# Kernel tuning notes

Hardware: AMD Instinct MI355X
Metric: run time of the kernel (lower is better)

## Reference

```python
"""Two-layer bidirectional hybrid encoder trunk (interleaved token mixers).

Layer i uses token mixer (i mod 2):
  mixer 0: windowed grouped-query attention (+-128 tokens), learned per-head sink logit,
           rotary positions, computed over banded 128-query blocks;
  mixer 1: short gated convolution y = W_out(B * conv3(C * (W_in x))), centred width-3 depthwise conv.
Every layer is followed by a gated MLP whose gate branch passes through a centred depthwise
width-3 convolution over positions before SiLU. Sandwich RMSNorm around every sub-layer.

Inputs:  x (BATCH, SEQ, D_MODEL) float32, positions (SEQ,) int32, plus parameters.
Output:  (BATCH, SEQ, D_MODEL).
"""
import math
import jax, jax.numpy as jnp
from jax import lax

D_MODEL = 1024
BATCH = 16
SEQ = 2048
DEPTH = 2

N_MIXERS = 2
N_HEADS = 16
N_KV_HEADS = 4
HEAD_DIM = 64
GROUP = N_HEADS // N_KV_HEADS
Q_DIM = N_HEADS * HEAD_DIM
KV_DIM = N_KV_HEADS * HEAD_DIM
QKV_DIM = Q_DIM + 2 * KV_DIM
WINDOW = 128
BLOCK = 128
ROPE_THETA = 10000.0
CONV_WIDTH = 3
CONV_DIM = D_MODEL
D_FF = 2816
RMS_EPS = 1e-6
NEG_INF = -1e30
N_ATTN_LAYERS = (DEPTH + 1) // 2
N_CONV_LAYERS = DEPTH // 2


def _rmsnorm(x, g):
    xf = x.astype(jnp.float32)
    y = xf * lax.rsqrt(jnp.mean(xf * xf, axis=-1, keepdims=True) + RMS_EPS)
    return (y * g.astype(jnp.float32)).astype(x.dtype)


def _dwconv3(x, w):
    xp = jnp.pad(x, ((0, 0), (1, 1), (0, 0)))
    return xp[:, :-2] * w[0] + xp[:, 1:-1] * w[1] + xp[:, 2:] * w[2]


def _rope_tables(positions, dtype):
    inv_freq = ROPE_THETA ** (-jnp.arange(0, HEAD_DIM, 2, dtype=jnp.float32) / HEAD_DIM)
    ang = positions.astype(jnp.float32)[:, None] * inv_freq[None, :]
    ang = jnp.concatenate([ang, ang], axis=-1)
    return jnp.cos(ang).astype(dtype), jnp.sin(ang).astype(dtype)


def _rotate_half(x):
    x1, x2 = jnp.split(x, 2, axis=-1)
    return jnp.concatenate([-x2, x1], axis=-1)


def _windowed_gqa(h, w_qkv, sink, w_o, cos, sin):
    B, S, _ = h.shape
    nb = S // BLOCK
    qkv = h @ w_qkv
    q = qkv[..., :Q_DIM].reshape(B, S, N_KV_HEADS, GROUP, HEAD_DIM)
    k = qkv[..., Q_DIM:Q_DIM + KV_DIM].reshape(B, S, N_KV_HEADS, HEAD_DIM)
    v = qkv[..., Q_DIM + KV_DIM:].reshape(B, S, N_KV_HEADS, HEAD_DIM)
    cq, sq = cos[None, :, None, None, :], sin[None, :, None, None, :]
    ck, sk = cos[None, :, None, :], sin[None, :, None, :]
    q = q * cq + _rotate_half(q) * sq
    k = k * ck + _rotate_half(k) * sk

    q_blk = q.reshape(B, nb, BLOCK, N_KV_HEADS, GROUP, HEAD_DIM).transpose(1, 0, 2, 3, 4, 5)

    def band(t):
        tp = jnp.pad(t, ((0, 0), (BLOCK, BLOCK), (0, 0), (0, 0)))
        tp = tp.reshape(B, nb + 2, BLOCK, N_KV_HEADS, HEAD_DIM)
        win = jnp.concatenate([tp[:, 0:nb], tp[:, 1:nb + 1], tp[:, 2:nb + 2]], axis=2)
        return win.transpose(1, 0, 2, 3, 4)

    k_win, v_win = band(k), band(v)
    r = jnp.arange(BLOCK)[:, None]
    t = jnp.arange(3 * BLOCK)[None, :]
    in_band = jnp.abs(t - BLOCK - r) <= WINDOW
    sink_f = sink.astype(jnp.float32).reshape(N_KV_HEADS, GROUP)[None, :, :, None, None]
    scale = 1.0 / math.sqrt(HEAD_DIM)

    def one_block(args):
        blk, qb, kb, vb = args
        k_pos = blk * BLOCK - BLOCK + t
        valid = in_band & (k_pos >= 0) & (k_pos < S)
        s = jnp.einsum('bqngd,bknd->bngqk', qb, kb).astype(jnp.float32) * scale
        s = jnp.where(valid[None, None, None], s, NEG_INF)
        m = jnp.maximum(jnp.max(s, axis=-1, keepdims=True), sink_f)
        p = jnp.exp(s - m)
        denom = jnp.sum(p, axis=-1, keepdims=True) + jnp.exp(sink_f - m)
        p = (p / denom).astype(vb.dtype)
        return jnp.einsum('bngqk,bknd->bqngd', p, vb)

    o = lax.map(one_block, (jnp.arange(nb), q_blk, k_win, v_win))
    o = o.transpose(1, 0, 2, 3, 4, 5).reshape(B, S, Q_DIM)
    return o @ w_o


def _short_conv_mixer(h, w_in, conv_w, w_out):
    bcx = h @ w_in
    b_gate, c_gate, xv = jnp.split(bcx, 3, axis=-1)
    y = b_gate * _dwconv3(c_gate * xv, conv_w)
    return y @ w_out


def _conv_glu_ffn(h, w_gate_up, conv_w, w_down):
    gu = h @ w_gate_up
    g, u = jnp.split(gu, 2, axis=-1)
    return (jax.nn.silu(_dwconv3(g, conv_w)) * u) @ w_down


def setup_inputs(seed: int = 0) -> dict:
    key = jax.random.key(seed)
    ks = jax.random.split(key, 12)
    f32 = jnp.float32

    def dense(k, shape, fan_in):
        return jax.random.normal(k, shape, f32) * fan_in ** -0.5

    return {
        "x": jax.random.normal(ks[0], (BATCH, SEQ, D_MODEL), f32),
        "positions": jnp.arange(SEQ, dtype=jnp.int32),
        "attn_w_qkv": dense(ks[1], (N_ATTN_LAYERS, D_MODEL, QKV_DIM), D_MODEL),
        "attn_sink": 0.5 * jax.random.normal(ks[2], (N_ATTN_LAYERS, N_HEADS), f32),
        "attn_w_o": dense(ks[3], (N_ATTN_LAYERS, Q_DIM, D_MODEL), Q_DIM),
        "conv_w_in": dense(ks[4], (N_CONV_LAYERS, D_MODEL, 3 * CONV_DIM), D_MODEL),
        "conv_w": dense(ks[5], (N_CONV_LAYERS, CONV_WIDTH, CONV_DIM), CONV_WIDTH),
        "conv_w_out": dense(ks[6], (N_CONV_LAYERS, CONV_DIM, D_MODEL), CONV_DIM),
        "norm_gains": 1.0 + 0.05 * jax.random.normal(ks[7], (DEPTH, 4, D_MODEL), f32),
        "ffn_w_gate_up": dense(ks[8], (DEPTH, D_MODEL, 2 * D_FF), D_MODEL),
        "ffn_conv_w": dense(ks[9], (DEPTH, CONV_WIDTH, D_FF), CONV_WIDTH),
        "ffn_w_down": dense(ks[10], (DEPTH, D_FF, D_MODEL), D_FF),
    }


def reference(x, positions, attn_w_qkv, attn_sink, attn_w_o, conv_w_in, conv_w, conv_w_out,
              norm_gains, ffn_w_gate_up, ffn_conv_w, ffn_w_down):
    cos, sin = _rope_tables(positions, x.dtype)
    h = x
    for i in range(DEPTH):
        g_pre_mix, g_post_mix, g_pre_ffn, g_post_ffn = (norm_gains[i, j] for j in range(4))
        hn = _rmsnorm(h, g_pre_mix)
        if i % N_MIXERS == 0:
            a = i // N_MIXERS
            mix = _windowed_gqa(hn, attn_w_qkv[a], attn_sink[a], attn_w_o[a], cos, sin)
        else:
            c = i // N_MIXERS
            mix = _short_conv_mixer(hn, conv_w_in[c], conv_w[c], conv_w_out[c])
        h = h + _rmsnorm(mix, g_post_mix)
        f = _conv_glu_ffn(_rmsnorm(h, g_pre_ffn), ffn_w_gate_up[i], ffn_conv_w[i], ffn_w_down[i])
        h = h + _rmsnorm(f, g_post_ffn)
    return h
```

## Files before the change

### kernel.hip

```cpp
#include <hip/hip_runtime.h>
#include <hip/hip_cooperative_groups.h>
#include <cstdio>
#include <cstdint>
namespace cg = cooperative_groups;
namespace pg8 {
#define PG8_LAS __attribute__((address_space(3)))
typedef unsigned short bf16_t;
typedef short bf16x8 __attribute__((ext_vector_type(8)));
typedef float f32x4 __attribute__((ext_vector_type(4)));
typedef unsigned u32x4 __attribute__((ext_vector_type(4)));
constexpr int BM = 256, BK = 64, HALF = 128, HTB = HALF * BK * 2  , STAGE_BYTES = 8 * HTB, NXCD = 8, WGM = 8;

__host__ __device__ __forceinline__ int lds_byte(int r, int c) { const int st = (r >> 4) * 2 + (c >> 5), rr = r & 15, cc = c & 31, ob = rr * 64 + cc * 2; return st * 1024 + (ob ^ (((ob >> 9) & 1) << 5)); }
__host__ __device__ __forceinline__ void stage_rc(int b, int& R, int& C) { const int st = b / 1024, sb = b % 1024, swz = sb ^ (((sb >> 9) & 1) << 5); R = (st >> 1) * 16 + swz / 64; C = (st & 1) * 32 + (swz % 64) / 2; }
__host__ __device__ __forceinline__ int perm32(int rho) { const int n = rho >> 4, i = rho & 15; return 8 * (i >> 2) + 4 * n + (i & 3); }

typedef unsigned u32x2 __attribute__((ext_vector_type(2)));
struct Unit { int pm, pn, w; };
struct Gemm { const bf16_t* A; const bf16_t* Bt; int M, N, K; const bf16_t* A2; const bf16_t* Bt2; };

struct StaticOrder {
    int nM, nN, nwg, G, c, n2;
    __host__ __device__ void init(int M, int N, int G_, int c_, int n2_ = 0) { nM = M / BM; nN = N / BM; nwg = nM * nN; G = G_; c = c_; n2 = n2_; }
    __host__ __device__ bool next(int i, Unit& u) const {
// ... 79 lines not shown
#pragma unroll
            for (int ai = 0; ai < 2; ++ai)
#pragma unroll
                for (int m = 0; m < 4; ++m) {
                    const int row = row0 + ai * HALF + m * 16, s = row & 2047; const float rr = rs[row];
                    const bf16_t* gp = G + (size_t)row * ldc + col;
                    const u32x4 zc = *(const u32x4*)gp;
                    u32x4 zp = (u32x4){0u, 0u, 0u, 0u}, zn = (u32x4){0u, 0u, 0u, 0u};
                    if (s > 0) zp = *(const u32x4*)(gp - ldc);
                    if (s < 2047) zn = *(const u32x4*)(gp + ldc);
                    f32x4 za = w0a * bf_lo4(zp) + w1a * bf_lo4(zc) + w2a * bf_lo4(zn);
                    f32x4 zb = w0b * bf_hi4(zp) + w1b * bf_hi4(zc) + w2b * bf_hi4(zn);
                    f32x4 oa, ob;
                    if (MODE == 0) { oa = acc[ai][bj][m][0] * za * rr; ob = acc[ai][bj][m][1] * zb * rr; }
                    else {
#pragma unroll
                        for (int e = 0; e < 4; ++e) {
                            oa[e] = za[e] * __builtin_amdgcn_rcpf(1.0f + __builtin_amdgcn_exp2f(za[e] * -1.4426950408889634f)) * acc[ai][bj][m][0][e];
                            ob[e] = zb[e] * __builtin_amdgcn_rcpf(1.0f + __builtin_amdgcn_exp2f(zb[e] * -1.4426950408889634f)) * acc[ai][bj][m][1][e]; }
                    }
                    *(u32x4*)(O + (size_t)row * ldc + col) = pack8(oa, ob);
                    if (m & 1) asm volatile("" ::: "memory");
                }
        }
    }
};

__device__ __forceinline__ float dpp_shr1(float oldv, float src) { return __int_as_float(__builtin_amdgcn_update_dpp(__float_as_int(oldv), __float_as_int(src), 0x111, 0xf, 0xf, false)); }
__device__ __forceinline__ float dpp_shl1(float oldv, float src) { return __int_as_float(__builtin_amdgcn_update_dpp(__float_as_int(oldv), __float_as_int(src), 0x101, 0xf, 0xf, false)); }
__device__ __forceinline__ float dpp_ror1(float src) { return __int_as_float(__builtin_amdgcn_update_dpp(0, __float_as_int(src), 0x121, 0xf, 0xf, false)); }
__device__ __forceinline__ float dpp_ror15(float src) { return __int_as_float(__builtin_amdgcn_update_dpp(0, __float_as_int(src), 0x12F, 0xf, 0xf, false)); }
struct EpiGU {
    static constexpr bool PERM = true, AFTER_DRAIN = false;
    const bf16_t* GH; const float* cw; bf16_t* ACT; PG8_LAS unsigned char* xlds; int ff; const float* rs;
    __device__ __forceinline__ void operator()(f32x4 (&acc)[2][2][4][2], const Unit& u, int wr, int wc, int fr, int fq) const {
        const int colg = 32 * wc + 8 * fq, ch0 = u.pn * HALF + colg, pmod = u.pm & 7;
        { float rr[2][4];
#pragma unroll
            for (int ai = 0; ai < 2; ++ai)
#pragma unroll
                for (int m = 0; m < 4; ++m) rr[ai][m] = rs[u.pm * BM + ai * HALF + wr * 64 + m * 16 + fr];
#pragma unroll
            for (int ai = 0; ai < 2; ++ai)
#pragma unroll
                for (int m = 0; m < 4; ++m)
#pragma unroll
                    for (int bj = 0; bj < 2; ++bj)
#pragma unroll
                        for (int n = 0; n < 2; ++n) acc[ai][bj][m][n] = acc[ai][bj][m][n] * rr[ai][m]; }
        u32x4 topv = (u32x4){0u, 0u, 0u, 0u}, botv = (u32x4){0u, 0u, 0u, 0u}; float rtop = 0.f, rbot = 0.f;
        if (wr == 0 && fr == 0 && pmod != 0) { topv = *(const u32x4*)(GH + (size_t)(2 * u.pm) * (2 * ff) + u.pn * BM + colg); rtop = rs[u.pm * BM - 1]; }
        if (wr == 1 && fr == 15 && pmod != 7) { botv = *(const u32x4*)(GH + (size_t)(2 * (u.pm + 1) + 1) * (2 * ff) + u.pn * BM + colg); rbot = rs[u.pm * BM + BM]; }
        PG8_LAS float* XF = (PG8_LAS float*)xlds; PG8_LAS float* XL = XF + 4 * HALF;
        if (fr == 0) {
#pragma unroll
            for (int ai = 0; ai < 2; ++ai)
#pragma unroll
                for (int n = 0; n < 2; ++n) *(PG8_LAS f32x4*)(XF + (2 * ai + wr) * HALF + colg + 4 * n) = acc[ai][0][0][n];
        }
        if (fr == 15) {
#pragma unroll
            for (int ai = 0; ai < 2; ++ai)
#pragma unroll
                for (int n = 0; n < 2; ++n) *(PG8_LAS f32x4*)(XL + (2 * ai + wr) * HALF + colg + 4 * n) = acc[ai][0][3][n];
        }
        asm volatile("s_waitcnt lgkmcnt(0)" ::: "memory"); __builtin_amdgcn_s_barrier(); asm volatile("" ::: "memory");
#pragma unroll
        for (int ai = 0; ai < 2; ++ai) {
            const int k = 2 * ai + wr;
            f32x4 pr[2], nx[2];
#pragma unroll
            for (int n = 0; n < 2; ++n) {
                pr[n] = (k == 0) ? (n == 0 ? bf_lo4(topv) : bf_hi4(topv)) * rtop : *(const PG8_LAS f32x4*)(XL + (k - 1) * HALF + colg + 4 * n);
                nx[n] = (k == 3) ? (n == 0 ? bf_lo4(botv) : bf_hi4(botv)) * rbot : *(const PG8_LAS f32x4*)(XF + ((k + 1) & 3) * HALF + colg + 4 * n);
            }
#pragma unroll
            for (int n = 0; n < 2; ++n) {
                const f32x4 w0 = *(const f32x4*)(cw + ch0 + 4 * n), w1 = *(const f32x4*)(cw + ff + ch0 + 4 * n), w2 = *(const f32x4*)(cw + 2 * ff + ch0 + 4 * n);
#pragma unroll
                for (int m = 0; m < 4; ++m) {
                    f32x4 o;
#pragma unroll
                    for (int e = 0; e < 4; ++e) {
                        const float g = acc[ai][0][m][n][e];
                        const float oldp = (m == 0) ? pr[n][e] : dpp_ror1(acc[ai][0][m > 0 ? m - 1 : 0][n][e]);
                        const float oldn = (m == 3) ? nx[n][e] : dpp_ror15(acc[ai][0][m < 3 ? m + 1 : 3][n][e]);
                        const float P = dpp_shr1(oldp, g), N = dpp_shl1(oldn, g);
                        const float z = w0[e] * P + w1[e] * g + w2[e] * N;
                        o[e] = z * __builtin_amdgcn_rcpf(1.0f + __builtin_amdgcn_exp2f(z * -1.4426950408889634f)) * acc[ai][1][m][n][e];
                    }
                    u32x2 w; w.x = cvt_pk_bf16(o[0], o[1]); w.y = cvt_pk_bf16(o[2], o[3]);
                    *(u32x2*)(ACT + (size_t)(u.pm * BM + ai * HALF + wr * 64 + m * 16 + fr) * ff + ch0 + 4 * n) = w;
                }
            }
        }
    }
};

template <class Epi, class Sched, bool ALIGN_EPI = false, bool SP2 = false>
__device__ __forceinline__ void gemm_phase(PG8_LAS unsigned char* lds, const Gemm g, const Sched& S, const Epi& E) {
    int tid_ = threadIdx.x; asm volatile("" : "+v"(tid_));
    const int tid = tid_, wid = __builtin_amdgcn_readfirstlane(tid >> 6), lane = tid & 63, wr = wid >> 2, wc = wid & 3, fr = lane & 15, fq = lane >> 4;
    const int K = g.K, nt = K / BK;
    unsigned voffA[2], voffB[2];
#pragma unroll
    for (int i = 0; i < 2; ++i) { int R, C; stage_rc(tid * 16 + i * 8192, R, C); const int Rb = Epi::PERM ? ((R & ~31) + perm32(R & 31)) : R;
        voffA[i] = (unsigned)(R * K + C) * 2u; voffB[i] = (unsigned)(Rb * K + C) * 2u; }
    const size_t kstep = (size_t)(BK * 2);
    const size_t hstep = (size_t)HALF * K * 2;
    const size_t tstep = 2 * hstep;
    const unsigned ldsw = (unsigned)wid * 1024u;
    const int aoff = lds_byte(wr * 64 + fr, fq * 8), boff = lds_byte(wc * 32 + fr, fq * 8);
#define PG8_SA(b, h) (((b) * 2 + (h)) * HTB)
#define PG8_SB(b, h) ((4 + (b) * 2 + (h)) * HTB)
#define PG8_STAGE(bufoff, gbase, voff) do { _Pragma("unroll") for (int _i = 0; _i < 2; ++_i) \
        __builtin_amdgcn_global_load_lds((const unsigned*)((const char*)(gbase) + (voff)[_i]), (PG8_LAS unsigned*)(lds + (bufoff) + ldsw + _i * 8192), 16, 0, 0); } while (0)
#define PG8_LDA(dst, b, h) do { _Pragma("unroll") for (int m = 0; m < 4; ++m) _Pragma("unroll") for (int k = 0; k < 2; ++k) dst[m][k] = *(const PG8_LAS bf16x8*)(lds + PG8_SA(b, h) + aoff + m * 2048 + k * 1024); } while (0)
#define PG8_LDB(dst, b, h) do { _Pragma("unroll") for (int n = 0; n < 2; ++n) _Pragma("unroll") for (int k = 0; k < 2; ++k) dst[n][k] = *(const PG8_LAS bf16x8*)(lds + PG8_SB(b, h) + boff + n * 2048 + k * 1024); } while (0)
#define PG8_MMA(ai, bj, At, Bt) do { __builtin_amdgcn_s_setprio(1); _Pragma("unroll") for (int m = 0; m < 4; ++m) _Pragma("unroll") for (int n = 0; n < 2; ++n) _Pragma("unroll") for (int k = 0; k < 2; ++k) \
        acc[ai][bj][m][n] = __builtin_amdgcn_mfma_f32_16x16x32_bf16(Bt[n][k], At[m][k], acc[ai][bj][m][n], 0, 0, 0); __builtin_amdgcn_s_setprio(0); } while (0)
#define PG8_WAIT_V(n) asm volatile("s_waitcnt vmcnt(" #n ")" ::: "memory")
#define PG8_WAIT_L(n) asm volatile("s_waitcnt lgkmcnt(" #n ")" ::: "memory")
#define PG8_BAR __builtin_amdgcn_s_barrier()
// ... 79 lines not shown
    PG8_WAIT_V(0);
    if constexpr (!ALIGN_EPI) { if (wr == 0) PG8_BAR; }
    PG8_BAR;
    if constexpr (Epi::AFTER_DRAIN) { E.fused(acc, cur, wr, wc, fr, fq, lds, wid, lane); S.done(cur); }
#undef PG8_SA
#undef PG8_SB
#undef PG8_STAGE
#undef PG8_LDA
#undef PG8_LDB
#undef PG8_MMA
#undef PG8_WAIT_V
#undef PG8_WAIT_L
#undef PG8_BAR
#undef PG8_SCHED
}
}

constexpr int BATCH = 16, SEQ = 2048, DM = 1024, MTOK = BATCH * SEQ, NQKV = 1536, FF = 2816, NH = 16, NKV = 4, HD = 64;
constexpr float RMS_EPS = 1e-6f, LOG2E = 1.4426950408889634f;
constexpr int NWAVES = 8;
#define LAS __attribute__((address_space(3)))
typedef unsigned short bf16;
typedef float f32x4 __attribute__((ext_vector_type(4)));
typedef float f32x16 __attribute__((ext_vector_type(16)));
typedef unsigned u32x4 __attribute__((ext_vector_type(4)));
typedef unsigned u32x2 __attribute__((ext_vector_type(2)));
typedef short bf16x8 __attribute__((ext_vector_type(8)));

constexpr size_t MiB = 1u << 20;
constexpr size_t WS_WQKV = 0, WS_WO = 3 * MiB, WS_WIN = 5 * MiB, WS_WOUT = 11 * MiB, WS_WGU = 13 * MiB  , WS_WD = 35 * MiB  ;
constexpr size_t WS_ROPE = 46 * MiB;
constexpr size_t WS_CTL = 46 * MiB + 768 * 1024;
constexpr size_t WS_RS = 46 * MiB + 832 * 1024;
constexpr size_t WS_XNB = 47 * MiB;
constexpr size_t WS_GH = 48 * MiB;
constexpr size_t WS_XN = 52 * MiB;
constexpr size_t WS_Y = 116 * MiB;
constexpr size_t WS_ACT = 180 * MiB;
constexpr size_t WS_Q = 180 * MiB, WS_K = 244 * MiB, WS_VT = 260 * MiB;
constexpr size_t WS_P = 180 * MiB, WS_Y2 = 244 * MiB;
constexpr size_t WS_END = 356 * MiB;

constexpr int LDS_BYTES = 147456, LDS_BARST = 131072 + 64, LDS_XCH = 131072 + 1024;
constexpr int BAR_WORDS = 3456;

__device__ __forceinline__ unsigned f2bf(float f) { unsigned u = __builtin_bit_cast(unsigned, f); return (u + 0x7fffu + ((u >> 16) & 1u)) >> 16; }
__device__ __forceinline__ unsigned pk2(float lo, float hi) { return f2bf(lo) | (f2bf(hi) << 16); }
__device__ __forceinline__ float wave_sum(float v) {
#pragma unroll
    for (int o = 1; o < 64; o <<= 1) v += __shfl_xor(v, o);
    return v;
}

#define RLX_AGENT __ATOMIC_RELAXED, __HIP_MEMORY_SCOPE_AGENT
#define XB_TMO      128
#define XB_XCNT(j)  (256  + 64 * (j))
#define XB_XSUB(j)  (1280 + 64 * (j))
#define XB_XGEN(j)  (2304 + 64 * (j))
#define XB_TOP      3328
#define XB_TOPGEN   3392
#define XCD_BAR_WORDS 3456
#define XB_SPIN_CAP (1u << 18)

__device__ __forceinline__ unsigned xb_ld(unsigned* p)              { return __hip_atomic_load(p, __ATOMIC_RELAXED, __HIP_MEMORY_SCOPE_AGENT); }
__device__ __forceinline__ unsigned xb_add(unsigned* p, unsigned v) { return __hip_atomic_fetch_add(p, v, __ATOMIC_RELAXED, __HIP_MEMORY_SCOPE_AGENT); }
__device__ __forceinline__ unsigned xb_xcc_id() { return (unsigned)__builtin_amdgcn_s_getreg((3 << 11) | 20) & 0xFu; }
#define XB_SPIN(cond, bar) do { unsigned _sp = 0; while (cond) { __builtin_amdgcn_s_sleep(1); \
    if ((++_sp & 255u) == 0u) { if (xb_ld(&(bar)[XB_TMO])) break; if (_sp > XB_SPIN_CAP) { atomicAdd(&(bar)[XB_TMO], 1u); break; } } } } while (0)

struct XcdBarrier {
    unsigned* bar; unsigned x;
    volatile LAS unsigned* st;
};

// ... 113 lines not shown
                    mrun[qt] += dl; lrun[qt] *= alpha;
#pragma unroll
                    for (int r = 0; r < 16; ++r) { s[qt][r] -= dl; o[qt][0][r] *= alpha; o[qt][1][r] *= alpha; }
                }
                float ls = 0.f;
#pragma unroll
                for (int r = 0; r < 16; ++r) { const float p = __builtin_amdgcn_exp2f(s[qt][r]); s[qt][r] = p; ls += p; }
                lrun[qt] += ls;
                u32x4 p0, p1;
                p0.x = pg8::cvt_pk_bf16(s[qt][0], s[qt][1]); p0.y = pg8::cvt_pk_bf16(s[qt][2], s[qt][3]); p0.z = pg8::cvt_pk_bf16(s[qt][4], s[qt][5]); p0.w = pg8::cvt_pk_bf16(s[qt][6], s[qt][7]);
                p1.x = pg8::cvt_pk_bf16(s[qt][8], s[qt][9]); p1.y = pg8::cvt_pk_bf16(s[qt][10], s[qt][11]); p1.z = pg8::cvt_pk_bf16(s[qt][12], s[qt][13]); p1.w = pg8::cvt_pk_bf16(s[qt][14], s[qt][15]);
                const bf16x8 pf0 = __builtin_bit_cast(bf16x8, p0), pf1 = __builtin_bit_cast(bf16x8, p1);
#pragma unroll
                for (int dt = 0; dt < 2; ++dt) { o[qt][dt] = MFMA32(vf[dt][0], pf0, o[qt][dt]); o[qt][dt] = MFMA32(vf[dt][1], pf1, o[qt][dt]); }
            }
        }
#pragma unroll
        for (int qt = 0; qt < 2; ++qt) {
            const float lt = lrun[qt] + __shfl_xor(lrun[qt], 32) + __builtin_amdgcn_exp2f(sink2 - mrun[qt]);
            const float inv = 1.0f / lt;
            bf16* orow = O + (qrow0 + qt * 32 + i32) * 1024 + h * 64 + 4 * hi;
#pragma unroll
            for (int dt = 0; dt < 2; ++dt)
#pragma unroll
                for (int r4 = 0; r4 < 4; ++r4) { u32x2 w; w.x = pg8::cvt_pk_bf16(o[qt][dt][4 * r4] * inv, o[qt][dt][4 * r4 + 1] * inv); w.y = pg8::cvt_pk_bf16(o[qt][dt][4 * r4 + 2] * inv, o[qt][dt][4 * r4 + 3] * inv);
                    *(u32x2*)(orow + dt * 32 + 8 * r4) = w; }
        }
        __syncthreads();
    }
}
}

template <bool FIRST, bool LAST>
__device__ __forceinline__ void seam_pass(const float* xin, bf16* hb, const bf16* y, const float* gpost, float* outp, float* rs, bf16* xnb) {
    int tid_ = threadIdx.x; asm volatile("" : "+v"(tid_)); const int lane = tid_ & 63, wave = __builtin_amdgcn_readfirstlane(tid_ >> 6);
    const int gw = blockIdx.x * NWAVES + wave, NGW = gridDim.x * NWAVES;
    f32x4 g[4];
#pragma unroll
    for (int j = 0; j < 4; ++j) g[j] = *(const f32x4*)(gpost + 4 * lane + 256 * j);
    for (int row0 = 2 * gw; row0 < MTOK; row0 += 2 * NGW) {
        f32x4 yv[2][4], hv[2][4];
#pragma unroll
        for (int q = 0; q < 2; ++q) { const size_t off = (size_t)(row0 + q) * DM + 4 * lane;
#pragma unroll
            for (int j = 0; j < 4; ++j) { const u32x2 w = *(const u32x2*)(y + off + 256 * j);
                yv[q][j] = (f32x4){__uint_as_float(w.x << 16), __uint_as_float(w.x & 0xffff0000u), __uint_as_float(w.y << 16), __uint_as_float(w.y & 0xffff0000u)};
                if (FIRST) hv[q][j] = *(const f32x4*)(xin + off + 256 * j);
                else { const u32x2 hw = *(const u32x2*)(hb + off + 256 * j);
                    hv[q][j] = (f32x4){__uint_as_float(hw.x << 16), __uint_as_float(hw.x & 0xffff0000u), __uint_as_float(hw.y << 16), __uint_as_float(hw.y & 0xffff0000u)}; } } }
#pragma unroll
        for (int q = 0; q < 2; ++q) { const int row = row0 + q; const size_t off = (size_t)row * DM + 4 * lane;
            float ss = 0.f;
#pragma unroll
            for (int j = 0; j < 4; ++j) ss += (yv[q][j][0] * yv[q][j][0] + yv[q][j][1] * yv[q][j][1]) + (yv[q][j][2] * yv[q][j][2] + yv[q][j][3] * yv[q][j][3]);
            const float a = 1.0f / sqrtf(wave_sum(ss) * (1.0f / DM) + RMS_EPS);
            float s2 = 0.f;
#pragma unroll
            for (int j = 0; j < 4; ++j) { const f32x4 hn = hv[q][j] + (yv[q][j] * a) * g[j];
                if (LAST) *(f32x4*)(outp + off + 256 * j) = hn;
                else { u32x2 w; w.x = pk2(hn[0], hn[1]); w.y = pk2(hn[2], hn[3]); *(u32x2*)(hb + off + 256 * j) = w;
                    s2 += (hn[0] * hn[0] + hn[1] * hn[1]) + (hn[2] * hn[2] + hn[3] * hn[3]);
                    const int rl = row & 255;
                    if (rl == 255 && row + 1 < MTOK) *(u32x2*)(xnb + (size_t)(2 * ((row + 1) >> 8)) * DM + 4 * lane + 256 * j) = w;
                    if (rl == 0) *(u32x2*)(xnb + (size_t)(2 * (row >> 8) + 1) * DM + 4 * lane + 256 * j) = w; } }
            if (!LAST) { const float r2 = 1.0f / sqrtf(wave_sum(s2) * (1.0f / DM) + RMS_EPS); if (lane == 0) rs[row] = r2; }
        }
    }
}
__device__ __forceinline__ void cast_rows(const float* x, bf16* hb, float* rs) {
    int tid_ = threadIdx.x; asm volatile("" : "+v"(tid_)); const int lane = tid_ & 63, wave = __builtin_amdgcn_readfirstlane(tid_ >> 6);
    const int gw = blockIdx.x * NWAVES + wave, NGW = gridDim.x * NWAVES;
    for (int row0 = 2 * gw; row0 < MTOK; row0 += 2 * NGW) {
        f32x4 v[2][4];
#pragma unroll
        for (int q = 0; q < 2; ++q)
#pragma unroll
            for (int j = 0; j < 4; ++j) v[q][j] = *(const f32x4*)(x + (size_t)(row0 + q) * DM + 4 * lane + 256 * j);
#pragma unroll
        for (int q = 0; q < 2; ++q) { const size_t off = (size_t)(row0 + q) * DM + 4 * lane; float ss = 0.f;
#pragma unroll
            for (int j = 0; j < 4; ++j) { ss += (v[q][j][0] * v[q][j][0] + v[q][j][1] * v[q][j][1]) + (v[q][j][2] * v[q][j][2] + v[q][j][3] * v[q][j][3]);
                u32x2 w; w.x = pk2(v[q][j][0], v[q][j][1]); w.y = pk2(v[q][j][2], v[q][j][3]); *(u32x2*)(hb + off + 256 * j) = w; }
            const float r = 1.0f / sqrtf(wave_sum(ss) * (1.0f / DM) + RMS_EPS); if (lane == 0) rs[row0 + q] = r; }
    }
}

__device__ __forceinline__ int map_col(int mode, int n) {
    if (mode == 1) {
        if (n >= 1280) return n;
        const int p = n & 63, j = p >> 3, e = p & 7; return (n & ~63) + (e < 4 ? 4 * j + e : 32 + 4 * j + (e - 4));
    }
    if (mode == 2) {
        if (n >= 2048) return n - 2048;
        const int j = n >> 8, hsel = (n >> 7) & 1, i = n & 127; return 1024 + hsel * 1024 + 128 * j + i;
    }
    if (mode == 3) { const int j = n >> 8, hsel = (n >> 7) & 1, i = n & 127; return hsel * FF + 128 * j + i; }
    return n;
}
__device__ __forceinline__ void transpose_item(const float* W, int K, int N, bf16* WT, int mode, const float* gain, LAS float* scr, int item, int lane) {
    const int nblk = N / 32, kb = item / nblk, nb = item % nblk, k0 = 64 * kb, n0 = 32 * nb;
    const int src = map_col(mode, n0 + (lane & 31));
#pragma unroll 8
    for (int i = 0; i < 32; ++i) { const int kk = 2 * i + (lane >> 5); scr[kk * 33 + (lane & 31)] = W[(size_t)(k0 + kk) * N + src] * (gain ? gain[k0 + kk] : 1.0f); }
    asm volatile("s_waitcnt lgkmcnt(0)" ::: "memory");
    const int c = lane & 7;
#pragma unroll
    for (int j = 0; j < 4; ++j) { const int n = (lane >> 3) + 8 * j; const LAS float* s = scr + (8 * c) * 33 + n;
        u32x4 o; o.x = pk2(s[0 * 33], s[1 * 33]); o.y = pk2(s[2 * 33], s[3 * 33]); o.z = pk2(s[4 * 33], s[5 * 33]); o.w = pk2(s[6 * 33], s[7 * 33]);
        *(u32x4*)(WT + (size_t)(n0 + n) * K + k0 + 8 * c) = o; }
    asm volatile("s_waitcnt lgkmcnt(0)" ::: "memory");
}
__device__ const float INV_FREQ[32] = {1.000000000e+00f, 7.498942614e-01f, 5.623413324e-01f, 4.216965139e-01f, 3.162277639e-01f, 2.371373773e-01f, 1.778279394e-01f, 1.333521307e-01f, 1.000000015e-01f, 7.498941571e-02f, 5.623413250e-02f, 4.216965288e-02f, 3.162277490e-02f, 2.371373773e-02f, 1.778279431e-02f, 1.333521493e-02f, 9.999999776e-03f, 7.498941850e-03f, 5.623413250e-03f, 4.216964822e-03f, 3.162277630e-03f, 2.371373586e-03f, 1.778279431e-03f, 1.333521446e-03f, 1.000000047e-03f, 7.498942432e-04f, 5.623413017e-04f, 4.216965172e-04f, 3.162277571e-04f, 2.371373703e-04f, 1.778279402e-04f, 1.333521504e-04f};
__device__ __forceinline__ void sincos_f64(float angf, float& c, float& s) {
    const double a = (double)angf, k = __builtin_rint(a * 0.63661977236758134308);
    double r = __builtin_fma(-k, 1.57079632679489655800e+00, a); r = __builtin_fma(-k, 6.12323399573676603587e-17, r);
    const double r2 = r * r;
    double sp = -1.0 / 1307674368000.0; sp = sp * r2 + 1.0 / 6227020800.0; sp = sp * r2 - 1.0 / 39916800.0; sp = sp * r2 + 1.0 / 362880.0; sp = sp * r2 - 1.0 / 5040.0; sp = sp * r2 + 1.0 / 120.0; sp = sp * r2 - 1.0 / 6.0; sp = sp * r2 + 1.0;
    double cp = 1.0 / 20922789888000.0; cp = cp * r2 - 1.0 / 87178291200.0; cp = cp * r2 + 1.0 / 479001600.0; cp = cp * r2 - 1.0 / 3628800.0; cp = cp * r2 + 1.0 / 40320.0; cp = cp * r2 - 1.0 / 720.0; cp = cp * r2 + 1.0 / 24.0; cp = cp * r2 - 0.5; cp = cp * r2 + 1.0;
    const double sr = sp * r, cr = cp; const int q = (int)((long long)k & 3);
    const double cc = (q == 0) ? cr : (q == 1) ? -sr : (q == 2) ? -cr : sr;
    const double sv = (q == 0) ? sr : (q == 1) ? cr : (q == 2) ? -sr : -cr;
    c = (float)cc; s = (float)sv;
}

#ifndef PHASES
#define PHASES 0xffff
#endif
#define PH(k) ((PHASES >> (k)) & 1)
#ifndef DUP_MASK
#define DUP_MASK 0
#endif
#define REP(k) for (int rep_ = 0; rep_ < 1 + ((DUP_MASK >> (k)) & 1); ++rep_)
struct Args { const float* in[12]; float* out; unsigned char* ws; };

typedef const Args __attribute__((address_space(4)))* ArgsP;
#define PTRS ArgsP ap_ = (ArgsP)__builtin_amdgcn_kernarg_segment_ptr(); asm volatile("" : "+s"(ap_)); \
    unsigned char* ws = ap_->ws; (void)ws; \
    const float* x = ap_->in[0]; const int* positions = (const int*)ap_->in[1]; const float* w_qkv = ap_->in[2]; const float* sink = ap_->in[3]; const float* w_o = ap_->in[4]; \
    const float* w_in = ap_->in[5]; const float* conv_w = ap_->in[6]; const float* w_out = ap_->in[7]; const float* gains = ap_->in[8]; const float* w_gu = ap_->in[9]; \
    const float* ffn_cw = ap_->in[10]; const float* w_dn = ap_->in[11]; float* out = ap_->out; \
    bf16* Wqkv_t = (bf16*)(ws + WS_WQKV); bf16* Wo_t = (bf16*)(ws + WS_WO); bf16* Win_t = (bf16*)(ws + WS_WIN); bf16* Wout_t = (bf16*)(ws + WS_WOUT); \
    bf16* Wgu_t = (bf16*)(ws + WS_WGU); bf16* Wd_t = (bf16*)(ws + WS_WD); float* rcos = (float*)(ws + WS_ROPE); float* rsin = rcos + SEQ * 32; \
    float* RS = (float*)(ws + WS_RS); (void)RS; bf16* XN = (bf16*)(ws + WS_XN); bf16* XNB = (bf16*)(ws + WS_XNB); bf16* GH = (bf16*)(ws + WS_GH); (void)XNB; (void)GH; bf16* Y = (bf16*)(ws + WS_Y); bf16* ACT = (bf16*)(ws + WS_ACT); \
    bf16* QB = (bf16*)(ws + WS_Q); bf16* KB = (bf16*)(ws + WS_K); bf16* VT = (bf16*)(ws + WS_VT); bf16* PB = (bf16*)(ws + WS_P); bf16* Y2 = (bf16*)(ws + WS_Y2); \
    (void)x; (void)positions; (void)w_qkv; (void)sink; (void)w_o; (void)w_in; (void)conv_w; (void)w_out; (void)gains; (void)w_gu; (void)ffn_cw; (void)w_dn; (void)out; \
    (void)Wqkv_t; (void)Wo_t; (void)Win_t; (void)Wout_t; (void)Wgu_t; (void)Wd_t; (void)rcos; (void)rsin; (void)XN; (void)Y; (void)ACT; (void)QB; (void)KB; (void)VT; (void)PB; (void)Y2; \
    const int G = gridDim.x; (void)G

__global__ void __launch_bounds__(NWAVES * 64, 2) fwd_megakernel(Args args) {
    extern __shared__ __attribute__((aligned(16))) unsigned char lds_raw[];
    LAS unsigned char* lds = (LAS unsigned char*)lds_raw;
    cg::grid_group grid = cg::this_grid();
#define SYNC() do { ArgsP bp_ = (ArgsP)__builtin_amdgcn_kernarg_segment_ptr(); XcdBarrier b_; b_.bar = (unsigned*)(bp_->ws + WS_CTL); b_.x = xb_xcc_id(); b_.st = (volatile LAS unsigned*)(lds + LDS_BARST); xcd_barrier(b_); } while (0)
    if (threadIdx.x == 0) { ((volatile LAS unsigned*)(lds + LDS_BARST))[0] = 0u; ((volatile LAS unsigned*)(lds + LDS_BARST))[1] = 0u; }
    if (blockIdx.x == 0) { unsigned* ctl = (unsigned*)(args.ws + WS_CTL); for (int i = threadIdx.x; i < BAR_WORDS; i += NWAVES * 64) ctl[i] = 0u; }
    __syncthreads();

    REP(0) if (PH(0)) {
        PTRS;
        int tid_ = threadIdx.x; asm volatile("" : "+v"(tid_)); const int tid = tid_, lane = tid & 63, wave = __builtin_amdgcn_readfirstlane(tid >> 6);
        LAS float* scr = (LAS float*)(lds + wave * 16384);
        const int gw = blockIdx.x * NWAVES + wave, NGW = G * NWAVES;
        constexpr int I_QKV = 16 * (NQKV / 32), I_O = 16 * 32, I_IN = 16 * 96, I_OUT = 16 * 32, I_GU = 16 * (2 * FF / 32), I_D = (FF / 64) * 32;
        constexpr int NITEMS = I_QKV + I_O + I_IN + I_OUT + 2 * I_GU + 2 * I_D;
        for (int it = gw; it < NITEMS; it += NGW) {
            int r = it;
            if (r < I_QKV) { transpose_item(w_qkv, DM, NQKV, Wqkv_t, 1, gains, scr, r, lane); continue; } r -= I_QKV;
            if (r < I_O) { transpose_item(w_o, DM, DM, Wo_t, 0, nullptr, scr, r, lane); continue; } r -= I_O;
            if (r < I_IN) { transpose_item(w_in, DM, 3 * DM, Win_t, 2, gains + 4 * DM, scr, r, lane); continue; } r -= I_IN;
            if (r < I_OUT) { transpose_item(w_out, DM, DM, Wout_t, 0, nullptr, scr, r, lane); continue; } r -= I_OUT;
            if (r < I_GU) { transpose_item(w_gu, DM, 2 * FF, Wgu_t, 3, gains + 2 * DM, scr, r, lane); continue; } r -= I_GU;
            if (r < I_GU) { transpose_item(w_gu + (size_t)DM * 2 * FF, DM, 2 * FF, Wgu_t + (size_t)2 * FF * DM, 3, gains + 6 * DM, scr, r, lane); continue; } r -= I_GU;
            if (r < I_D) { transpose_item(w_dn, FF, DM, Wd_t, 0, nullptr, scr, r, lane); continue; } r -= I_D;
            transpose_item(w_dn + (size_t)FF * DM, FF, DM, Wd_t + (size_t)DM * FF, 0, nullptr, scr, r, lane);
        }
        for (int e = blockIdx.x * (NWAVES * 64) + tid; e < SEQ * 32; e += G * NWAVES * 64) {
            const int s = e >> 5, i = e & 31; const float ang = (float)positions[s] * INV_FREQ[i];
            float c, sn; sincos_f64(ang, c, sn); rcos[e] = c; rsin[e] = sn;
        }
        cast_rows(x, XN, RS);
    }
    grid.sync();
    if (threadIdx.x == 0) (void)xb_add(&((unsigned*)(args.ws + WS_CTL))[XB_XCNT(xb_xcc_id())], 1u);
    REP(1) if (PH(1)) {
        PTRS;
        pg8::Gemm g{XN, Wqkv_t, MTOK, 1280, DM, Wqkv_t + (size_t)1280 * DM, XN}; pg8::StaticOrder S; S.init(MTOK, 1280, G, (int)blockIdx.x, MTOK / 256);
        pg8::EpiQKV E{QB, (long)((WS_K - WS_Q) / 2), (long)((WS_VT - WS_Q) / 2), rcos, rsin, RS, 0.125f * LOG2E, MTOK};
        pg8::gemm_phase<pg8::EpiQKV, pg8::StaticOrder, true, true>(lds, g, S, E);
    }
    SYNC();
#ifdef PROBE_ATT2
    { PTRS; att::attn_phase(lds, QB, (bf16*)(ws + WS_END), KB, VT, sink); }
#endif
    if (PH(2)) { PTRS; att::attn_phase(lds, QB, QB, KB, VT, sink); }
    SYNC();
    REP(3) if (PH(3)) {
        PTRS;
        pg8::Gemm g{QB, Wo_t, MTOK, DM, DM, nullptr, nullptr}; pg8::StaticOrder S; S.init(MTOK, DM, G, (int)blockIdx.x);
        pg8::EpiStore E{Y, DM};
        pg8::gemm_phase<pg8::EpiStore, pg8::StaticOrder, true, true>(lds, g, S, E);
    }
    SYNC();
    REP(4) if (PH(4)) { PTRS; seam_pass<true, false>(x, XN, Y, gains + 1 * DM, nullptr, RS, XNB); }
    SYNC();
#pragma unroll 1
    for (int layer = 0; layer < 2; ++layer) {
        if (PH(5) && layer == 1) {
            REP(7) if (PH(7)) {
                PTRS;
                pg8::Gemm g{XN, Win_t, MTOK, 2048, DM, nullptr, nullptr}; pg8::StaticOrder S; S.init(MTOK, 2048, G, (int)blockIdx.x);
                pg8::EpiCX E{PB, RS};
                pg8::gemm_phase<pg8::EpiCX, pg8::StaticOrder, true, true>(lds, g, S, E);
            }
            SYNC();
            REP(8) if (PH(8)) {
                PTRS;
                pg8::Gemm g{XN, Win_t + (size_t)2048 * DM, MTOK, DM, DM, nullptr, nullptr}; pg8::StaticOrder S; S.init(MTOK, DM, G, (int)blockIdx.x);
                pg8::EpiConv<0> E{PB, conv_w, Y2, DM, RS};
                pg8::gemm_phase<pg8::EpiConv<0>, pg8::StaticOrder, true, true>(lds, g, S, E);
            }
            SYNC();
            REP(9) if (PH(9)) {
                PTRS;
                pg8::Gemm g{Y2, Wout_t, MTOK, DM, DM, nullptr, nullptr}; pg8::StaticOrder S; S.init(MTOK, DM, G, (int)blockIdx.x);
                pg8::EpiStore E{Y, DM};
                pg8::gemm_phase<pg8::EpiStore, pg8::StaticOrder, true, true>(lds, g, S, E);
            }
            SYNC();
            { PTRS; seam_pass<false, false>(nullptr, XN, Y, gains + 5 * DM, nullptr, RS, XNB); }
            SYNC();
        }
        if (!PH(6)) continue;
        REP(10) if (PH(10)) {
            PTRS; const bf16* Wg = Wgu_t + (size_t)layer * 2 * FF * DM;
            pg8::Gemm g{XNB, Wg, 256, 2 * FF, DM, nullptr, nullptr}; pg8::StaticOrder S; S.init(256, 2 * FF, G, (int)blockIdx.x);
            pg8::EpiStore E{GH, 2 * FF};
            pg8::gemm_phase<pg8::EpiStore, pg8::StaticOrder, true, true>(lds, g, S, E);
        }
        SYNC();
        REP(11) if (PH(11)) {
            PTRS; const bf16* Wg = Wgu_t + (size_t)layer * 2 * FF * DM;
            pg8::Gemm g{XN, Wg, MTOK, 2 * FF, DM, nullptr, nullptr}; pg8::StaticOrder S; S.init(MTOK, 2 * FF, G, (int)blockIdx.x);
            pg8::EpiGU E{GH, ffn_cw + (size_t)layer * 3 * FF, ACT, lds + LDS_XCH, FF, RS};
            pg8::gemm_phase<pg8::EpiGU, pg8::StaticOrder, true, true>(lds, g, S, E);
        }
        SYNC();
#ifdef PROBE_PLAINUP
        if (layer == 0) {
            PTRS; const bf16* Wg = Wgu_t + (size_t)layer * 2 * FF * DM;
            pg8::Gemm g{XN, Wg, MTOK, 2 * FF, DM, nullptr, nullptr}; pg8::StaticOrder S; S.init(MTOK, 2 * FF, G, (int)blockIdx.x);
            pg8::EpiStore E{(bf16*)(ws + WS_END), DM};
            pg8::gemm_phase<pg8::EpiStore, pg8::StaticOrder, true, true>(lds, g, S, E);
        }
#endif
        REP(12) if (PH(12)) {
            PTRS; const bf16* Wd = Wd_t + (size_t)layer * DM * FF;
            pg8::Gemm g{ACT, Wd, MTOK, DM, FF, nullptr, nullptr}; pg8::StaticOrder S; S.init(MTOK, DM, G, (int)blockIdx.x);
            pg8::EpiStore E{Y, DM};
            pg8::gemm_phase<pg8::EpiStore, pg8::StaticOrder, true, true>(lds, g, S, E);
        }
        SYNC();
        { PTRS; if (layer == 0) seam_pass<false, false>(nullptr, XN, Y, gains + 3 * DM, nullptr, RS, XNB); else seam_pass<false, true>(nullptr, XN, Y, gains + 7 * DM, out, nullptr, nullptr); }
        if (layer == 0) SYNC();
    }
}

extern "C" void kernel_launch(void* const* d_in, const int* in_sizes, int n_in, void* d_out, int out_size, void* d_ws, size_t ws_size, hipStream_t stream) {
    static int grid = 0;
    if (grid == 0) {
        if (n_in != 12 || in_sizes[0] != MTOK * DM || out_size != MTOK * DM || ws_size < WS_END) { fprintf(stderr, "kernel_launch: unexpected shapes / workspace (n_in %d, in0 %d, out %d, ws %zu)\n", n_in, n_in > 0 ? in_sizes[0] : -1, out_size, ws_size); grid = -1; return; }
        int dev = 0, cus = 0, per_cu = 0;
        hipGetDevice(&dev); hipDeviceGetAttribute(&cus, hipDeviceAttributeMultiprocessorCount, dev);
        if (hipFuncSetAttribute((const void*)fwd_megakernel, hipFuncAttributeMaxDynamicSharedMemorySize, LDS_BYTES) != hipSuccess) { fprintf(stderr, "kernel_launch: hipFuncSetAttribute failed\n"); grid = -1; return; }
        if (hipOccupancyMaxActiveBlocksPerMultiprocessor(&per_cu, (const void*)fwd_megakernel, NWAVES * 64, LDS_BYTES) != hipSuccess || per_cu < 1) { fprintf(stderr, "kernel_launch: occupancy query says %d\n", per_cu); per_cu = 1; }
        (void)hipGetLastError();
        grid = cus * per_cu;
    }
    if (grid < 0) return;
    Args a{};
    for (int i = 0; i < 12; ++i) a.in[i] = (const float*)d_in[i];
    a.out = (float*)d_out; a.ws = (unsigned char*)d_ws;
    void* kargs[] = {&a};
    hipError_t e = hipLaunchCooperativeKernel((const void*)fwd_megakernel, dim3(grid), dim3(NWAVES * 64), kargs, LDS_BYTES, stream);
    if (e != hipSuccess) fprintf(stderr, "kernel_launch: cooperative launch failed: %s (grid %d)\n", hipGetErrorString(e), grid);
}
```

Baseline: 1.817 ms.

## Replace FFN halo GEMM phase with stored edge partials and pre-down-proj fixup

The separate halo gate-up GEMM over boundary rows, its grid-wide sync and the seam-pass writes of boundary rows are removed. The conv at tile edges now uses zero padding. The gate-up epilogue saves fp32 edge partial conv sums, up values and raw gate values to a workspace buffer. Before the down-projection GEMM, each block recomputes the activations of its tiles' first and last rows from the neighbour tile's saved gate values. This removes a grid barrier and a small, poorly parallel GEMM, at the cost of extra fp32 edge stores and some duplicated fixup work across blocks that share a row tile.

```diff
diff --git a/kernel.hip b/kernel.hip
--- a/kernel.hip
+++ b/kernel.hip
@@ -135,7 +135,7 @@
 __device__ __forceinline__ float dpp_ror15(float src) { return __int_as_float(__builtin_amdgcn_update_dpp(0, __float_as_int(src), 0x12F, 0xf, 0xf, false)); }
 struct EpiGU {
     static constexpr bool PERM = true, AFTER_DRAIN = false;
-    const bf16_t* GH; const float* cw; bf16_t* ACT; PG8_LAS unsigned char* xlds; int ff; const float* rs;
+    float* EDGE; const float* cw; bf16_t* ACT; PG8_LAS unsigned char* xlds; int ff; const float* rs;
     __device__ __forceinline__ void operator()(f32x4 (&acc)[2][2][4][2], const Unit& u, int wr, int wc, int fr, int fq) const {
         const int colg = 32 * wc + 8 * fq, ch0 = u.pn * HALF + colg, pmod = u.pm & 7;
         { float rr[2][4];
@@ -151,9 +151,6 @@
                     for (int bj = 0; bj < 2; ++bj)
 #pragma unroll
                         for (int n = 0; n < 2; ++n) acc[ai][bj][m][n] = acc[ai][bj][m][n] * rr[ai][m]; }
-        u32x4 topv = (u32x4){0u, 0u, 0u, 0u}, botv = (u32x4){0u, 0u, 0u, 0u}; float rtop = 0.f, rbot = 0.f;
-        if (wr == 0 && fr == 0 && pmod != 0) { topv = *(const u32x4*)(GH + (size_t)(2 * u.pm) * (2 * ff) + u.pn * BM + colg); rtop = rs[u.pm * BM - 1]; }
-        if (wr == 1 && fr == 15 && pmod != 7) { botv = *(const u32x4*)(GH + (size_t)(2 * (u.pm + 1) + 1) * (2 * ff) + u.pn * BM + colg); rbot = rs[u.pm * BM + BM]; }
         PG8_LAS float* XF = (PG8_LAS float*)xlds; PG8_LAS float* XL = XF + 4 * HALF;
         if (fr == 0) {
 #pragma unroll
@@ -174,24 +171,27 @@
             f32x4 pr[2], nx[2];
 #pragma unroll
             for (int n = 0; n < 2; ++n) {
-                pr[n] = (k == 0) ? (n == 0 ? bf_lo4(topv) : bf_hi4(topv)) * rtop : *(const PG8_LAS f32x4*)(XL + (k - 1) * HALF + colg + 4 * n);
-                nx[n] = (k == 3) ? (n == 0 ? bf_lo4(botv) : bf_hi4(botv)) * rbot : *(const PG8_LAS f32x4*)(XF + ((k + 1) & 3) * HALF + colg + 4 * n);
+                pr[n] = (k == 0) ? (f32x4){0.f, 0.f, 0.f, 0.f} : *(const PG8_LAS f32x4*)(XL + ((k + 3) & 3) * HALF + colg + 4 * n);
+                nx[n] = (k == 3) ? (f32x4){0.f, 0.f, 0.f, 0.f} : *(const PG8_LAS f32x4*)(XF + ((k + 1) & 3) * HALF + colg + 4 * n);
             }
 #pragma unroll
             for (int n = 0; n < 2; ++n) {
                 const f32x4 w0 = *(const f32x4*)(cw + ch0 + 4 * n), w1 = *(const f32x4*)(cw + ff + ch0 + 4 * n), w2 = *(const f32x4*)(cw + 2 * ff + ch0 + 4 * n);
 #pragma unroll
                 for (int m = 0; m < 4; ++m) {
-                    f32x4 o;
+                    f32x4 o, zz;
 #pragma unroll
                     for (int e = 0; e < 4; ++e) {
                         const float g = acc[ai][0][m][n][e];
                         const float oldp = (m == 0) ? pr[n][e] : dpp_ror1(acc[ai][0][m > 0 ? m - 1 : 0][n][e]);
                         const float oldn = (m == 3) ? nx[n][e] : dpp_ror15(acc[ai][0][m < 3 ? m + 1 : 3][n][e]);
                         const float P = dpp_shr1(oldp, g), N = dpp_shl1(oldn, g);
-                        const float z = w0[e] * P + w1[e] * g + w2[e] * N;
+                        const float z = w0[e] * P + w1[e] * g + w2[e] * N; zz[e] = z;
                         o[e] = z * __builtin_amdgcn_rcpf(1.0f + __builtin_amdgcn_exp2f(z * -1.4426950408889634f)) * acc[ai][1][m][n][e];
                     }
+                    if ((k == 0 && m == 0 && fr == 0) || (k == 3 && m == 3 && fr == 15)) {
+                        float* ep = EDGE + ((size_t)(u.pm * 2 + (k == 3 ? 1 : 0)) * 3) * ff + ch0 + 4 * n;
+                        *(f32x4*)ep = zz; *(f32x4*)(ep + ff) = acc[ai][1][m][n]; *(f32x4*)(ep + 2 * ff) = acc[ai][0][m][n]; }
                     u32x2 w; w.x = cvt_pk_bf16(o[0], o[1]); w.y = cvt_pk_bf16(o[2], o[3]);
                     *(u32x2*)(ACT + (size_t)(u.pm * BM + ai * HALF + wr * 64 + m * 16 + fr) * ff + ch0 + 4 * n) = w;
                 }
@@ -337,14 +337,13 @@
 constexpr size_t WS_ROPE = 46 * MiB;
 constexpr size_t WS_CTL = 46 * MiB + 768 * 1024;
 constexpr size_t WS_RS = 46 * MiB + 832 * 1024;
-constexpr size_t WS_XNB = 47 * MiB;
-constexpr size_t WS_GH = 48 * MiB;
-constexpr size_t WS_XN = 52 * MiB;
-constexpr size_t WS_Y = 116 * MiB;
-constexpr size_t WS_ACT = 180 * MiB;
-constexpr size_t WS_Q = 180 * MiB, WS_K = 244 * MiB, WS_VT = 260 * MiB;
-constexpr size_t WS_P = 180 * MiB, WS_Y2 = 244 * MiB;
-constexpr size_t WS_END = 356 * MiB;
+constexpr size_t WS_EDGE = 47 * MiB;
+constexpr size_t WS_XN = 56 * MiB;
+constexpr size_t WS_Y = 120 * MiB;
+constexpr size_t WS_ACT = 184 * MiB;
+constexpr size_t WS_Q = 184 * MiB, WS_K = 248 * MiB, WS_VT = 264 * MiB;
+constexpr size_t WS_P = 184 * MiB, WS_Y2 = 248 * MiB;
+constexpr size_t WS_END = 360 * MiB;
 
 constexpr int LDS_BYTES = 147456, LDS_BARST = 131072 + 64, LDS_XCH = 131072 + 1024;
 constexpr int BAR_WORDS = 3456;
@@ -524,7 +523,7 @@
 }
 
 template <bool FIRST, bool LAST>
-__device__ __forceinline__ void seam_pass(const float* xin, bf16* hb, const bf16* y, const float* gpost, float* outp, float* rs, bf16* xnb) {
+__device__ __forceinline__ void seam_pass(const float* xin, bf16* hb, const bf16* y, const float* gpost, float* outp, float* rs) {
     int tid_ = threadIdx.x; asm volatile("" : "+v"(tid_)); const int lane = tid_ & 63, wave = __builtin_amdgcn_readfirstlane(tid_ >> 6);
     const int gw = blockIdx.x * NWAVES + wave, NGW = gridDim.x * NWAVES;
     f32x4 g[4];
@@ -551,10 +550,7 @@
             for (int j = 0; j < 4; ++j) { const f32x4 hn = hv[q][j] + (yv[q][j] * a) * g[j];
                 if (LAST) *(f32x4*)(outp + off + 256 * j) = hn;
                 else { u32x2 w; w.x = pk2(hn[0], hn[1]); w.y = pk2(hn[2], hn[3]); *(u32x2*)(hb + off + 256 * j) = w;
-                    s2 += (hn[0] * hn[0] + hn[1] * hn[1]) + (hn[2] * hn[2] + hn[3] * hn[3]);
-                    const int rl = row & 255;
-                    if (rl == 255 && row + 1 < MTOK) *(u32x2*)(xnb + (size_t)(2 * ((row + 1) >> 8)) * DM + 4 * lane + 256 * j) = w;
-                    if (rl == 0) *(u32x2*)(xnb + (size_t)(2 * (row >> 8) + 1) * DM + 4 * lane + 256 * j) = w; } }
+                    s2 += (hn[0] * hn[0] + hn[1] * hn[1]) + (hn[2] * hn[2] + hn[3] * hn[3]); } }
             if (!LAST) { const float r2 = 1.0f / sqrtf(wave_sum(s2) * (1.0f / DM) + RMS_EPS); if (lane == 0) rs[row] = r2; }
         }
     }
@@ -615,6 +611,27 @@
     c = (float)cc; s = (float)sv;
 }
 
+__device__ __forceinline__ void ffn_edge_fix(const pg8::StaticOrder& S, const float* EDGE, const float* cw, bf16* ACT) {
+    int tid_ = threadIdx.x; asm volatile("" : "+v"(tid_)); const int tid = tid_;
+    pg8::Unit u;
+    for (int i = 0; S.next(i, u); ++i) {
+        const int pm = u.pm, pmod = pm & 7;
+        for (int idx = tid; idx < 2 * (FF / 4); idx += NWAVES * 64) {
+            const int r = idx / (FF / 4), c = (idx % (FF / 4)) * 4;
+            if ((r == 0 && pmod == 0) || (r == 1 && pmod == 7)) continue;
+            const float* ep = EDGE + ((size_t)(pm * 2 + r) * 3) * FF + c;
+            const float* nb = EDGE + ((size_t)((r == 0 ? pm - 1 : pm + 1) * 2 + (r == 0 ? 1 : 0)) * 3 + 2) * FF + c;
+            const f32x4 zp = *(const f32x4*)ep, uu = *(const f32x4*)(ep + FF), gn = *(const f32x4*)nb, w = *(const f32x4*)(cw + (r == 0 ? 0 : 2 * FF) + c);
+            f32x4 o;
+#pragma unroll
+            for (int e = 0; e < 4; ++e) { const float z = zp[e] + w[e] * gn[e]; o[e] = z * __builtin_amdgcn_rcpf(1.0f + __builtin_amdgcn_exp2f(z * -1.4426950408889634f)) * uu[e]; }
+            u32x2 pk; pk.x = pg8::cvt_pk_bf16(o[0], o[1]); pk.y = pg8::cvt_pk_bf16(o[2], o[3]);
+            *(u32x2*)(ACT + (size_t)(pm * 256 + (r == 0 ? 0 : 255)) * FF + c) = pk;
+        }
+    }
+    asm volatile("s_waitcnt vmcnt(0)" ::: "memory"); __syncthreads();
+}
+
 #ifndef PHASES
 #define PHASES 0xffff
 #endif
@@ -633,7 +650,7 @@
     const float* ffn_cw = ap_->in[10]; const float* w_dn = ap_->in[11]; float* out = ap_->out; \
     bf16* Wqkv_t = (bf16*)(ws + WS_WQKV); bf16* Wo_t = (bf16*)(ws + WS_WO); bf16* Win_t = (bf16*)(ws + WS_WIN); bf16* Wout_t = (bf16*)(ws + WS_WOUT); \
     bf16* Wgu_t = (bf16*)(ws + WS_WGU); bf16* Wd_t = (bf16*)(ws + WS_WD); float* rcos = (float*)(ws + WS_ROPE); float* rsin = rcos + SEQ * 32; \
-    float* RS = (float*)(ws + WS_RS); (void)RS; bf16* XN = (bf16*)(ws + WS_XN); bf16* XNB = (bf16*)(ws + WS_XNB); bf16* GH = (bf16*)(ws + WS_GH); (void)XNB; (void)GH; bf16* Y = (bf16*)(ws + WS_Y); bf16* ACT = (bf16*)(ws + WS_ACT); \
+    float* RS = (float*)(ws + WS_RS); (void)RS; bf16* XN = (bf16*)(ws + WS_XN); float* EDGE = (float*)(ws + WS_EDGE); (void)EDGE; bf16* Y = (bf16*)(ws + WS_Y); bf16* ACT = (bf16*)(ws + WS_ACT); \
     bf16* QB = (bf16*)(ws + WS_Q); bf16* KB = (bf16*)(ws + WS_K); bf16* VT = (bf16*)(ws + WS_VT); bf16* PB = (bf16*)(ws + WS_P); bf16* Y2 = (bf16*)(ws + WS_Y2); \
     (void)x; (void)positions; (void)w_qkv; (void)sink; (void)w_o; (void)w_in; (void)conv_w; (void)w_out; (void)gains; (void)w_gu; (void)ffn_cw; (void)w_dn; (void)out; \
     (void)Wqkv_t; (void)Wo_t; (void)Win_t; (void)Wout_t; (void)Wgu_t; (void)Wd_t; (void)rcos; (void)rsin; (void)XN; (void)Y; (void)ACT; (void)QB; (void)KB; (void)VT; (void)PB; (void)Y2; \
@@ -693,7 +710,7 @@
         pg8::gemm_phase<pg8::EpiStore, pg8::StaticOrder, true, true>(lds, g, S, E);
     }
     SYNC();
-    REP(4) if (PH(4)) { PTRS; seam_pass<true, false>(x, XN, Y, gains + 1 * DM, nullptr, RS, XNB); }
+    REP(4) if (PH(4)) { PTRS; seam_pass<true, false>(x, XN, Y, gains + 1 * DM, nullptr, RS); }
     SYNC();
 #pragma unroll 1
     for (int layer = 0; layer < 2; ++layer) {
@@ -719,21 +736,14 @@
                 pg8::gemm_phase<pg8::EpiStore, pg8::StaticOrder, true, true>(lds, g, S, E);
             }
             SYNC();
-            { PTRS; seam_pass<false, false>(nullptr, XN, Y, gains + 5 * DM, nullptr, RS, XNB); }
+            { PTRS; seam_pass<false, false>(nullptr, XN, Y, gains + 5 * DM, nullptr, RS); }
             SYNC();
         }
         if (!PH(6)) continue;
-        REP(10) if (PH(10)) {
-            PTRS; const bf16* Wg = Wgu_t + (size_t)layer * 2 * FF * DM;
-            pg8::Gemm g{XNB, Wg, 256, 2 * FF, DM, nullptr, nullptr}; pg8::StaticOrder S; S.init(256, 2 * FF, G, (int)blockIdx.x);
-            pg8::EpiStore E{GH, 2 * FF};
-            pg8::gemm_phase<pg8::EpiStore, pg8::StaticOrder, true, true>(lds, g, S, E);
-        }
-        SYNC();
         REP(11) if (PH(11)) {
             PTRS; const bf16* Wg = Wgu_t + (size_t)layer * 2 * FF * DM;
             pg8::Gemm g{XN, Wg, MTOK, 2 * FF, DM, nullptr, nullptr}; pg8::StaticOrder S; S.init(MTOK, 2 * FF, G, (int)blockIdx.x);
-            pg8::EpiGU E{GH, ffn_cw + (size_t)layer * 3 * FF, ACT, lds + LDS_XCH, FF, RS};
+            pg8::EpiGU E{EDGE, ffn_cw + (size_t)layer * 3 * FF, ACT, lds + LDS_XCH, FF, RS};
             pg8::gemm_phase<pg8::EpiGU, pg8::StaticOrder, true, true>(lds, g, S, E);
         }
         SYNC();
@@ -748,11 +758,12 @@
         REP(12) if (PH(12)) {
             PTRS; const bf16* Wd = Wd_t + (size_t)layer * DM * FF;
             pg8::Gemm g{ACT, Wd, MTOK, DM, FF, nullptr, nullptr}; pg8::StaticOrder S; S.init(MTOK, DM, G, (int)blockIdx.x);
+            ffn_edge_fix(S, EDGE, ffn_cw + (size_t)layer * 3 * FF, ACT);
             pg8::EpiStore E{Y, DM};
             pg8::gemm_phase<pg8::EpiStore, pg8::StaticOrder, true, true>(lds, g, S, E);
         }
         SYNC();
-        { PTRS; if (layer == 0) seam_pass<false, false>(nullptr, XN, Y, gains + 3 * DM, nullptr, RS, XNB); else seam_pass<false, true>(nullptr, XN, Y, gains + 7 * DM, out, nullptr, nullptr); }
+        { PTRS; if (layer == 0) seam_pass<false, false>(nullptr, XN, Y, gains + 3 * DM, nullptr, RS); else seam_pass<false, true>(nullptr, XN, Y, gains + 7 * DM, out, nullptr); }
         if (layer == 0) SYNC();
     }
 }
```

New measurement: 1.789 ms. Within noise of the previous version (-1.5%).
